# Kernel optimization log

Measured on AMD Instinct MI355X. Metric: run time of the kernel, lower is better.

## Reference

```python
import math
import functools
import jax
import jax.numpy as jnp
from jax import lax
import numpy as np

D_MODEL = 2048
BATCH = 4
SEQ = 4096
DEPTH = 2

GRID_W = 64
CTX_LEN = 256
CHUNK = 64
CONV_K = 3
N_MOD = 9
N_BRANCH = 3
D_FF = 11 * D_MODEL // 4
SSD_HEAD_DIM = 64
SSD_INNER = D_MODEL // 2
SSD_HEADS = SSD_INNER // SSD_HEAD_DIM
SSD_GROUPS = 4
SSD_HPG = SSD_HEADS // SSD_GROUPS
SSD_STATE = 64
SSD_XBC = SSD_INNER + 2 * SSD_GROUPS * SSD_STATE
ML_WIDTH = D_MODEL // 4
ML_HEADS = 4
ML_HEAD_DIM = ML_WIDTH // ML_HEADS
GLA_WIDTH = D_MODEL // 4
GLA_HEADS = 4
GLA_DV = GLA_WIDTH // GLA_HEADS
GLA_KEY_WIDTH = GLA_WIDTH // 2
GLA_DK = GLA_KEY_WIDTH // GLA_HEADS
GLA_RANK = 16
GLA_TAU = 16.0
DEEPNORM_ALPHA = (2 * DEPTH) ** 0.25
DEEPNORM_BETA = (8 * DEPTH) ** -0.25
EPS = 1e-5
IN_SIZES = (SSD_INNER, SSD_XBC, 2 * SSD_HEADS,
            ML_WIDTH, ML_WIDTH, ML_WIDTH, ML_WIDTH, 4 * ML_HEADS,
            GLA_KEY_WIDTH, GLA_KEY_WIDTH, GLA_WIDTH, GLA_WIDTH, 2 * GLA_RANK,
            N_BRANCH * D_MODEL)
IN_TOTAL = sum(IN_SIZES)


def _split(t, sizes):
    idx = [int(s) for s in np.cumsum(sizes)[:-1]]
    return jnp.split(t, idx, axis=-1)


def _chunks(t):
    return t.reshape(t.shape[0], t.shape[1] // CHUNK, CHUNK, *t.shape[2:])


def _causal_mask():
    return jnp.tril(jnp.ones((CHUNK, CHUNK), dtype=bool))


def layer_norm(x, g, b):
    xf = x.astype(jnp.float32)
    mu = jnp.mean(xf, axis=-1, keepdims=True)
    var = jnp.mean(jnp.square(xf - mu), axis=-1, keepdims=True)
    return ((xf - mu) * lax.rsqrt(var + EPS)).astype(x.dtype) * g + b


def group_norm(y, w, groups, center):
    shp = y.shape
    yf = y.astype(jnp.float32).reshape(*shp[:-1], groups, shp[-1] // groups)
    if center:
        yf = yf - jnp.mean(yf, axis=-1, keepdims=True)
    yf = yf * lax.rsqrt(jnp.mean(jnp.square(yf), axis=-1, keepdims=True) + EPS)
    return yf.reshape(shp).astype(y.dtype) * w


def swiglu(u, w_in, w_out):
    a, g = jnp.split(u @ w_in, 2, axis=-1)
    return (jax.nn.silu(g) * a) @ w_out


def short_conv(u, uc, w, b):
    bsz, T, ch = u.shape
    rows = T // GRID_W
    grid = u.reshape(bsz, rows, GRID_W, ch)
    y = lax.conv_general_dilated(grid, w[:, :, None, :], window_strides=(1, 1), padding='SAME',
                                 dimension_numbers=('NHWC', 'HWIO', 'NHWC'), feature_group_count=ch)
    yc = lax.conv_general_dilated(uc, w[1][:, None, :], window_strides=(1,), padding='SAME',
                                  dimension_numbers=('NWC', 'WIO', 'NWC'), feature_group_count=ch)
    return y.reshape(bsz, T, ch) + b, yc + b


def ssd_chunked(x, dt, bm, cm, state, need_out, a):
    out_dtype = x.dtype
    bsz, T = x.shape[:2]
    x, dt, bm, cm = (_chunks(t.astype(jnp.float32)) for t in (x, dt, bm, cm))
    acum = jnp.cumsum(dt * a, axis=2)
    a_end = acum[:, :, -1]
    w_end = jnp.exp(a_end[:, :, None] - acum) * dt
    s_loc = jnp.einsum('bclgn,bclgh,bclghp->bcghpn', bm, w_end, x)

    def step(h, inp):
        dec, s = inp
        return h * jnp.exp(dec)[..., None, None] + s, h

    h_fin, h_in = lax.scan(step, state, (jnp.moveaxis(a_end, 1, 0), jnp.moveaxis(s_loc, 1, 0)))
    if not need_out:
        return None, h_fin
    h_in = jnp.moveaxis(h_in, 0, 1)
    seg = acum[:, :, :, None] - acum[:, :, None, :]
    decay = jnp.exp(jnp.where(_causal_mask()[:, :, None, None], seg, -jnp.inf))
    cb = jnp.einsum('bclgn,bcsgn->bclsg', cm, bm)
    y = jnp.einsum('bclsg,bclsgh,bcsgh,bcsghp->bclghp', cb, decay, dt, x)
    y = y + jnp.einsum('bclgn,bcghpn,bclgh->bclghp', cm, h_in, jnp.exp(acum))
    return y.reshape(bsz, T, *y.shape[3:]).astype(out_dtype), h_fin


def mlstm_chunked(q, k, v, i_pre, f_pre, state, need_out):
    out_dtype = v.dtype
    bsz, T = v.shape[:2]
    q, k, v, ig, fg = (_chunks(t.astype(jnp.float32)) for t in (q, k, v, i_pre, f_pre))
    q = q * (ML_HEAD_DIM ** -0.5)
    b = jnp.cumsum(jax.nn.log_sigmoid(fg), axis=2)
    b_end = b[:, :, -1]
    a = b_end[:, :, None] - b + ig
    m_loc = jnp.max(a, axis=2)
    w = jnp.exp(a - m_loc[:, :, None])
    c_loc = jnp.einsum('bcjh,bcjhv,bcjhk->bchvk', w, v, k)
    n_loc = jnp.einsum('bcjh,bcjhk->bchk', w, k)

    def step(carry, inp):
        c_st, n_st, m_st = carry
        be, ml, cl, nl = inp
        m_new = jnp.maximum(be + m_st, ml)
        f_old = jnp.exp(be + m_st - m_new)
        f_new = jnp.exp(ml - m_new)
        new = (f_old[..., None, None] * c_st + f_new[..., None, None] * cl,
               f_old[..., None] * n_st + f_new[..., None] * nl,
               m_new)
        return new, carry

    fin, ent = lax.scan(step, state, tuple(jnp.moveaxis(t, 1, 0) for t in (b_end, m_loc, c_loc, n_loc)))
    if not need_out:
        return None, fin
    c_in, n_in, m_in = (jnp.moveaxis(t, 0, 1) for t in ent)
    dmat = b[:, :, :, None, :] - b[:, :, None, :, :] + ig[:, :, None, :, :]
    dmat = jnp.where(_causal_mask()[:, :, None], dmat, -jnp.inf)
    g = b + m_in[:, :, None, :]
    m_t = jnp.maximum(jnp.max(dmat, axis=3), g)
    s = jnp.exp(dmat - m_t[:, :, :, None, :]) * jnp.einsum('bcthk,bcjhk->bctjh', q, k)
    g_w = jnp.exp(g - m_t)
    num = jnp.einsum('bctjh,bcjhv->bcthv', s, v) + g_w[..., None] * jnp.einsum('bcthk,bchvk->bcthv', q, c_in)
    den = jnp.sum(s, axis=3) + g_w * jnp.einsum('bcthk,bchk->bcth', q, n_in)
    h = num / jnp.maximum(jnp.abs(den), jnp.exp(-m_t))[..., None]
    return h.reshape(bsz, T, *h.shape[3:]).astype(out_dtype), fin


def gla_chunked(q, k, v, log_a, state, need_out):
    out_dtype = v.dtype
    bsz, T = v.shape[:2]
    q, k, v, log_a = (_chunks(t.astype(jnp.float32)) for t in (q, k, v, log_a))
    q = q * (GLA_DK ** -0.5)
    b = jnp.cumsum(log_a, axis=2)
    b_end = b[:, :, -1]
    s_loc = jnp.einsum('bcjhk,bcjhv->bchkv', k * jnp.exp(b_end[:, :, None] - b), v)

    def step(s_st, inp):
        be, sl = inp
        return jnp.exp(be)[..., None] * s_st + sl, s_st

    s_fin, s_in = lax.scan(step, state, (jnp.moveaxis(b_end, 1, 0), jnp.moveaxis(s_loc, 1, 0)))
    if not need_out:
        return None, s_fin
    s_in = jnp.moveaxis(s_in, 0, 1)
    q_d = q * jnp.exp(b)
    k_d = k * jnp.exp(-b)
    att = jnp.where(_causal_mask(), jnp.einsum('bcthk,bcjhk->bchtj', q_d, k_d), 0.0)
    o = jnp.einsum('bchtj,bcjhv->bcthv', att, v) + jnp.einsum('bcthk,bchkv->bcthv', q_d, s_in)
    return o.reshape(bsz, T, *o.shape[3:]).astype(out_dtype), s_fin


def bidirectional(fn_f, fn_b, ctx_f, lat_f, ctx_b, lat_b, state0, need_ctx_out):
    rev = lambda ts: tuple(jnp.flip(t, axis=1) for t in ts)
    yc_f, s_f = fn_f(*ctx_f, state0, need_ctx_out)
    yl_f, _ = fn_f(*lat_f, s_f, True)
    yc_b, s_b = fn_b(*rev(ctx_b), state0, need_ctx_out)
    yl_b, _ = fn_b(*rev(lat_b), s_b, True)
    y_lat = yl_f + jnp.flip(yl_b, axis=1)
    y_ctx = (yc_f + jnp.flip(yc_b, axis=1)) if need_ctx_out else None
    return y_lat, y_ctx


def ssd_branch(lat, ctx, need_ctx_out, conv_w, conv_b, dt_bias, a_log, d_skip, norm_w, w_br):
    (z, xbc, dt), (zc, xbcc, dtc) = lat, ctx
    xbc, xbcc = short_conv(xbc, xbcc, conv_w, conv_b)

    def prep(t_xbc, t_dt):
        bsz, T = t_xbc.shape[:2]
        xs, bm, cm = _split(jax.nn.silu(t_xbc), (SSD_INNER, SSD_GROUPS * SSD_STATE, SSD_GROUPS * SSD_STATE))
        dts = jax.nn.softplus(t_dt.reshape(bsz, T, 2, SSD_GROUPS, SSD_HPG).astype(jnp.float32)
                              + dt_bias.reshape(2, SSD_GROUPS, SSD_HPG).astype(jnp.float32))
        return (xs.reshape(bsz, T, SSD_GROUPS, SSD_HPG, SSD_HEAD_DIM),
                bm.reshape(bsz, T, SSD_GROUPS, SSD_STATE),
                cm.reshape(bsz, T, SSD_GROUPS, SSD_STATE),
                dts[:, :, 0], dts[:, :, 1])

    xs, bm, cm, dt_f, dt_b = prep(xbc, dt)
    xsc, bmc, cmc, dtc_f, dtc_b = prep(xbcc, dtc)
    a = -jnp.exp(a_log.astype(jnp.float32)).reshape(2, SSD_GROUPS, SSD_HPG)
    state0 = jnp.zeros((xs.shape[0], SSD_GROUPS, SSD_HPG, SSD_HEAD_DIM, SSD_STATE), jnp.float32)
    y, yc = bidirectional(functools.partial(ssd_chunked, a=a[0]), functools.partial(ssd_chunked, a=a[1]),
                          (xsc, dtc_f, bmc, cmc), (xs, dt_f, bm, cm),
                          (xsc, dtc_b, bmc, cmc), (xs, dt_b, bm, cm), state0, need_ctx_out)

    def finish(yy, xx, zz):
        yy = (yy + d_skip.reshape(SSD_GROUPS, SSD_HPG, 1) * xx).reshape(zz.shape)
        return group_norm(yy * jax.nn.silu(zz), norm_w, SSD_GROUPS, False) @ w_br

    return finish(y, xs, z), (finish(yc, xsc, zc) if need_ctx_out else None)


def mlstm_branch(lat, ctx, need_ctx_out, conv_w, conv_b, gate_b, norm_w, w_br):
    (q, k, v, o, g), (qc, kc, vc, oc, gc) = lat, ctx
    qk, qkc = short_conv(jnp.concatenate([q, k], axis=-1), jnp.concatenate([qc, kc], axis=-1), conv_w, conv_b)

    def prep(t_qk, t_v, t_g):
        bsz, T = t_v.shape[:2]
        hq, hk = jnp.split(jax.nn.silu(t_qk), 2, axis=-1)
        hd = (bsz, T, ML_HEADS, ML_HEAD_DIM)
        gates = t_g.reshape(bsz, T, 2, 2, ML_HEADS) + gate_b
        return hq.reshape(hd), hk.reshape(hd), t_v.reshape(hd), gates

    hq, hk, hv, gt = prep(qk, v, g)
    hqc, hkc, hvc, gtc = prep(qkc, vc, gc)
    bsz = hq.shape[0]
    state0 = (jnp.zeros((bsz, ML_HEADS, ML_HEAD_DIM, ML_HEAD_DIM), jnp.float32),
              jnp.zeros((bsz, ML_HEADS, ML_HEAD_DIM), jnp.float32),
# ... rest of the reference not shown
```

## Files before the change

kernel.hip:

```cpp
#include <hip/hip_runtime.h>
#include <cstdio>
#include <cstdint>

#ifndef MK_PER_PHASE
#define MK_PER_PHASE 0
#endif
#ifndef PROBE
#define PROBE 0
#endif

namespace pg8 {
#define PG8_LAS __attribute__((address_space(3)))
typedef unsigned short bf16_t;
typedef short bf16x8 __attribute__((ext_vector_type(8)));
typedef float f32x4 __attribute__((ext_vector_type(4)));
typedef unsigned u32x4 __attribute__((ext_vector_type(4)));
constexpr int BM = 256, BK = 64, HALF = 128, HTB = HALF * BK * 2, STAGE_BYTES = 8 * HTB, NXCD = 8, WGM = 8;

__host__ __device__ __forceinline__ int lds_byte(int r, int c) { const int st = (r >> 4) * 2 + (c >> 5), rr = r & 15, cc = c & 31, ob = rr * 64 + cc * 2; return st * 1024 + (ob ^ (((ob >> 9) & 1) << 5)); }
__host__ __device__ __forceinline__ void stage_rc(int b, int& R, int& C) { const int st = b / 1024, sb = b % 1024, swz = sb ^ (((sb >> 9) & 1) << 5); R = (st >> 1) * 16 + swz / 64; C = (st & 1) * 32 + (swz % 64) / 2; }
__host__ __device__ __forceinline__ int perm32(int rho) { const int n = rho >> 4, i = rho & 15; return 8 * (i >> 2) + 4 * n + (i & 3); }

struct Unit { int pm, pn; };
struct Gemm { const bf16_t* A; const bf16_t* Bt; int M, N, K, lda, ldb; };
// ... 413 lines not shown
    __syncthreads();
    for (int i = F.tid; i < 5 * D; i += NWAVES * 64) { const int b = i / D, k = i % D; const float v = b < NB ? F.in[I_C][b * D + k] : F.in[I_CCTX][k]; ss[i] = silu_f(v); }
    __syncthreads();
    const int half = F.lane >> 5, cl = F.lane & 31;
    for (int unit = blockIdx.x; unit < 2 * (NMOD / 128); unit += F.G) {
        const int l = unit / (NMOD / 128), col0 = (unit % (NMOD / 128)) * 128;
        const float* wp = F.in[I_WMOD] + (size_t)l * D * NMOD + col0 + 4 * cl;
        f32x4 a0 = {0.f, 0.f, 0.f, 0.f}, a1 = a0, a2 = a0, a3 = a0, a4 = a0;
#pragma unroll 8
        for (int i = 0; i < 128; ++i) { const int k = 256 * F.wave + 2 * i + half; const f32x4 wv = *(const GAS f32x4*)(wp + (size_t)k * NMOD);
            a0 += ss[k] * wv; a1 += ss[D + k] * wv; a2 += ss[2 * D + k] * wv; a3 += ss[3 * D + k] * wv; a4 += ss[4 * D + k] * wv; }
#pragma unroll
        for (int j = 0; j < 4; ++j) { a0[j] += __shfl_xor(a0[j], 32); a1[j] += __shfl_xor(a1[j], 32); a2[j] += __shfl_xor(a2[j], 32); a3[j] += __shfl_xor(a3[j], 32); a4[j] += __shfl_xor(a4[j], 32); }
        if (F.lane < 32) { LAS f32x4* rp = (LAS f32x4*)(red + F.wave * 640) + cl; rp[0] = a0; rp[32] = a1; rp[64] = a2; rp[96] = a3; rp[128] = a4; }
        __syncthreads();
        for (int o = F.tid; o < 640; o += NWAVES * 64) { const int b = o / 128, cc = o % 128; float s = F.in[I_BMOD][l * NMOD + col0 + cc];
#pragma unroll
            for (int w = 0; w < 8; ++w) s += red[w * 640 + o];
            MOD[(size_t)(l * 5 + b) * NMOD + col0 + cc] = s; }
        __syncthreads();
    }
}
__device__ __forceinline__ void modulate_rows(Frame& F, int l, int k, int rows) {
    const float* MOD = (const float*)(F.ws + WS_MOD); bf16* U = (bf16*)(F.ws + WS_U);
    for (int r = F.gw; r < rows; r += F.NGW) {
        const int b = r < ML ? r / SEQ : NB;
        const float* hp = r < ML ? F.in[I_X] + (size_t)r * D : F.in[I_CTX] + (size_t)(r - ML) * D;
        const float* mA = MOD + (size_t)(l * 5 + b) * NMOD + (3 * k + 1) * D; const float* mB = MOD + (size_t)(l * 5 + b) * NMOD + (3 * k) * D;
#pragma unroll
        for (int j = 0; j < 8; ++j) { const int c = 4 * F.lane + 256 * j; const f32x4 h = *(const GAS f32x4*)(hp + c), a = *(const GAS f32x4*)(mA + c), bb = *(const GAS f32x4*)(mB + c);
            const f32x4 u = h * (1.0f + a) + bb; v2u w; w.x = pk2(u[0], u[1]); w.y = pk2(u[2], u[3]); *(GAS v2u*)(U + (size_t)r * D + c) = w; }
    }
}
__device__ __forceinline__ void ln_rows(Frame& F, int l, int k, float gate_scale, bool hin_input, int ln_idx, int lnx, int kn, bool write_u, bool final_out, int rows) {
    const float* MOD = (const float*)(F.ws + WS_MOD); bf16* U = (bf16*)(F.ws + WS_U); const bf16* Y = (const bf16*)(F.ws + WS_Y); float* H = (float*)(F.ws + WS_H);
    const float* lg = F.in[I_LNG] + (size_t)(l * 3 + ln_idx) * D; const float* lb = F.in[I_LNB] + (size_t)(l * 3 + ln_idx) * D;
    for (int r = F.gw; r < rows; r += F.NGW) {
        const int b = r < ML ? r / SEQ : NB;
        const float* hp = hin_input ? (r < ML ? F.in[I_X] + (size_t)r * D : F.in[I_CTX] + (size_t)(r - ML) * D) : H + (size_t)r * D;
        const float* mg = MOD + (size_t)(l * 5 + b) * NMOD + (3 * k + 2) * D;
        f32x4 t[8]; float s = 0.f;
#pragma unroll
        for (int j = 0; j < 8; ++j) { const int c = 4 * F.lane + 256 * j; const f32x4 h = *(const GAS f32x4*)(hp + c), g = *(const GAS f32x4*)(mg + c); const v2u yw = *(const GAS v2u*)(Y + (size_t)r * D + c);
            f32x4 y; y[0] = bflo(yw.x); y[1] = bfhi(yw.x); y[2] = bflo(yw.y); y[3] = bfhi(yw.y);
            t[j] = ALPHA * h + (gate_scale * g) * y; s += (t[j][0] + t[j][1]) + (t[j][2] + t[j][3]); }
        const float mean = wave_sum(s) * (1.f / D); float s2 = 0.f;
#pragma unroll
        for (int j = 0; j < 8; ++j) { t[j] = t[j] - mean; s2 += (t[j][0] * t[j][0] + t[j][1] * t[j][1]) + (t[j][2] * t[j][2] + t[j][3] * t[j][3]); }
        const float rstd = 1.f / sqrtf(wave_sum(s2) * (1.f / D) + EPS);
        const float* mA = MOD + (size_t)(lnx * 5 + b) * NMOD + (3 * kn + 1) * D; const float* mB = MOD + (size_t)(lnx * 5 + b) * NMOD + (3 * kn) * D;
#pragma unroll
        for (int j = 0; j < 8; ++j) { const int c = 4 * F.lane + 256 * j; const f32x4 g = *(const GAS f32x4*)(lg + c), be = *(const GAS f32x4*)(lb + c);
            const f32x4 o = t[j] * rstd * g + be;
            if (final_out) { if (r < ML) *(GAS f32x4*)(F.out + (size_t)r * D + c) = o; }
            else *(GAS f32x4*)(H + (size_t)r * D + c) = o;
            if (write_u) { const f32x4 a = *(const GAS f32x4*)(mA + c), bb = *(const GAS f32x4*)(mB + c); const f32x4 u = o * (1.0f + a) + bb;
                v2u w; w.x = pk2(u[0], u[1]); w.y = pk2(u[2], u[3]); *(GAS v2u*)(U + (size_t)r * D + c) = w; } }
    }
}
__device__ __forceinline__ void prep_phase(Frame& F, int l) {
    const bf16* P = (const bf16*)(F.ws + WS_BIG); bf16* CV = (bf16*)(F.ws + WS_CV); const float* PN = (const float*)(F.ws + WS_PN);
    const int gt = blockIdx.x * (NWAVES * 64) + F.tid, NT = F.G * NWAVES * 64;
    for (int it = gt; it < M * (CVW / 8); it += NT) {
        const int r = it / (CVW / 8), ch0 = (it % (CVW / 8)) * 8;
        const float* w9; const float* bs; int wst;
        if (ch0 < 1536) { w9 = F.in[I_SCW] + (size_t)l * 9 * 1536 + ch0; bs = F.in[I_SCB] + l * 1536 + ch0; wst = 1536; }
        else { w9 = F.in[I_MCW] + (size_t)l * 9 * 1024 + (ch0 - 1536); bs = F.in[I_MCB] + l * 1024 + (ch0 - 1536); wst = 1024; }
        f32x4 a0 = *(const GAS f32x4*)bs, a1 = *(const GAS f32x4*)(bs + 4);
        const bf16* pin = P + (size_t)r * NWIDE + PC_XBC + ch0;
        if (r < ML) { const int t = r % SEQ, gr = t >> 6, gc = t & 63;
#pragma unroll
            for (int dr = -1; dr <= 1; ++dr)
#pragma unroll
                for (int dc = -1; dc <= 1; ++dc) { if (gr + dr < 0 || gr + dr > 63 || gc + dc < 0 || gc + dc > 63) continue;
                    const v4u xv = *(const GAS v4u*)(pin + (ptrdiff_t)(dr * 64 + dc) * NWIDE); const float* wp = w9 + ((dr + 1) * 3 + (dc + 1)) * wst; const f32x4 w0 = *(const GAS f32x4*)wp, w1 = *(const GAS f32x4*)(wp + 4);
                    a0[0] += bflo(xv.x) * w0[0]; a0[1] += bfhi(xv.x) * w0[1]; a0[2] += bflo(xv.y) * w0[2]; a0[3] += bfhi(xv.y) * w0[3];
                    a1[0] += bflo(xv.z) * w1[0]; a1[1] += bfhi(xv.z) * w1[1]; a1[2] += bflo(xv.w) * w1[2]; a1[3] += bfhi(xv.w) * w1[3]; }
        } else { const int t = (r - ML) % CTXL;
#pragma unroll
            for (int dc = -1; dc <= 1; ++dc) { if (t + dc < 0 || t + dc >= CTXL) continue;
                const v4u xv = *(const GAS v4u*)(pin + (ptrdiff_t)dc * NWIDE); const float* wp = w9 + (3 + (dc + 1)) * wst; const f32x4 w0 = *(const GAS f32x4*)wp, w1 = *(const GAS f32x4*)(wp + 4);
                a0[0] += bflo(xv.x) * w0[0]; a0[1] += bfhi(xv.x) * w0[1]; a0[2] += bflo(xv.y) * w0[2]; a0[3] += bfhi(xv.y) * w0[3];
                a1[0] += bflo(xv.z) * w1[0]; a1[1] += bfhi(xv.z) * w1[1]; a1[2] += bflo(xv.w) * w1[2]; a1[3] += bfhi(xv.w) * w1[3]; }
        }
        v4u o; o.x = pk2(silu_f(a0[0]), silu_f(a0[1])); o.y = pk2(silu_f(a0[2]), silu_f(a0[3])); o.z = pk2(silu_f(a1[0]), silu_f(a1[1])); o.w = pk2(silu_f(a1[2]), silu_f(a1[3]));
        *(GAS v4u*)(CV + (size_t)r * CVW + ch0) = o;
    }
    float* DT = (float*)(F.ws + WS_DT); float* DA = (float*)(F.ws + WS_DA); float* MLG = (float*)(F.ws + WS_MLG); float* GD = (float*)(F.ws + WS_GD);
    for (int it = gt; it < M * 512; it += NT) {
        const int r = it >> 9, c = it & 511;
        const float* pn = PN + (size_t)r * 256;
        { const int d = c >> 8, j = c & 255; const float* w2 = F.in[I_GW2] + (size_t)(l * 2 + d) * 16 * 256 + j; float z = F.in[I_GB2][(l * 2 + d) * 256 + j];
          const f32x4 l0 = *(const GAS f32x4*)(pn + 32 + d * 16), l1 = *(const GAS f32x4*)(pn + 36 + d * 16), l2 = *(const GAS f32x4*)(pn + 40 + d * 16), l3 = *(const GAS f32x4*)(pn + 44 + d * 16);
#pragma unroll
          for (int q = 0; q < 4; ++q) { z += l0[q] * w2[q * 256]; z += l1[q] * w2[(4 + q) * 256]; z += l2[q] * w2[(8 + q) * 256]; z += l3[q] * w2[(12 + q) * 256]; }
          const float ls = fminf(z, 0.f) - log1pf(__expf(-fabsf(z)));
          GD[(size_t)r * 512 + c] = ls * (1.0f / 16.0f); }
        if (c < 32) { const float dt = softplus_f(pn[c] + F.in[I_SDTB][l * 32 + c]); DT[(size_t)r * 32 + c] = dt; }
        else if (c < 48) { const int i = c - 32; const float g = pn[64 + i] + F.in[I_MGB][l * 16 + i];
            MLG[(size_t)r * 16 + i] = ((i >> 2) & 1) ? (fminf(g, 0.f) - log1pf(__expf(-fabsf(g)))) : g; }
    }
    (void)DA;
}
#define LBAR() do { asm volatile("s_waitcnt lgkmcnt(0)" ::: "memory"); __builtin_amdgcn_s_barrier(); asm volatile("" ::: "memory"); } while (0)
typedef float f32x16 __attribute__((ext_vector_type(16)));
typedef short bf16x8v __attribute__((ext_vector_type(8)));
__device__ __forceinline__ void unpack8(const v4u w, float (&o)[8]) { o[0] = bflo(w.x); o[1] = bfhi(w.x); o[2] = bflo(w.y); o[3] = bfhi(w.y); o[4] = bflo(w.z); o[5] = bfhi(w.z); o[6] = bflo(w.w); o[7] = bfhi(w.w); }
template <int KS> __device__ __forceinline__ void mma_tile(f32x16& acc, const LAS unsigned char* A, int sa, int rA, const LAS unsigned char* B, int sb, int rB, int r, int h) {
#pragma unroll
    for (int s = 0; s < KS; ++s) { const int kb = (16 * s + 8 * h) * 2;
        const bf16x8v a = *(const LAS bf16x8v*)(A + (rA + r) * sa + kb), b = *(const LAS bf16x8v*)(B + (rB + r) * sb + kb);
        acc = __builtin_amdgcn_mfma_f32_32x32x16_bf16(a, b, acc, 0, 0, 0); }
}
__device__ __forceinline__ void store_tile_T(const f32x16& acc, LAS unsigned char* img, int stride, int row0, int k0, int r, int h) {
#pragma unroll
    for (int g = 0; g < 4; ++g) { v2u w; w.x = pk2(acc[4 * g], acc[4 * g + 1]); w.y = pk2(acc[4 * g + 2], acc[4 * g + 3]);
        *(LAS v2u*)(img + (row0 + r) * stride + (k0 + 8 * g + 4 * h) * 2) = w; }
}
__device__ __forceinline__ float wave_incl_scan(float v, int lane) {
#pragma unroll
    for (int o = 1; o < 64; o <<= 1) { const float t = __shfl_up(v, o); if (lane >= o) v += t; }
    return v;
}
__device__ __forceinline__ int scan_chunk_row0(int b, int d, int c) {
    if (c < CTXL / 64) return ML + b * CTXL + 64 * (d ? CTXL / 64 - 1 - c : c);
    const int lc = c - CTXL / 64; return b * SEQ + 64 * (d ? SEQ / 64 - 1 - lc : lc);
}
template <int KIND> __device__ __forceinline__ void scan_chunked(Frame& F, int l, int task) {
    constexpr int DK = KIND == 1 ? 128 : 64, NVT = KIND == 0 ? 2 : (KIND == 1 ? 5 : 4), DVR = KIND == 0 ? 64 : 128, NKT = DK / 32;
    constexpr int NST = NKT * NVT, NOT = 2 * NVT, ST_PW = (NST + 7) / 8, OT_PW = (NOT + 7) / 8;
    constexpr int SQ = (DK + 8) * 2, SJ = 144;
    constexpr int O_QA = 0, O_KA = O_QA + 64 * SQ, O_VT = O_KA + 64 * SQ, O_KET = O_VT + NVT * 32 * SJ, O_AIM = O_KET + DK * SJ, O_STI = O_AIM + 64 * SJ, O_TAB = O_STI + NVT * 32 * SQ;
    constexpr int O_BC = O_TAB + 2048;
    static_assert(O_TAB + 2048 + (KIND == 2 ? 16384 + 2048 : 0) <= RING_BYTES, "scan LDS");
    LAS unsigned char* L = F.lds;
// ... 182 lines not shown
            *(GAS v2u*)(ABR + (size_t)r * D + c) = o; }
#pragma unroll
        for (int j = 0; j < 4; ++j) { const int cl = 256 * (j & 1) + 4 * F.lane, c = (j < 2 ? 1024 : 1536) + cl;
            const f32x4 ya = *(const GAS f32x4*)(Y0 + (size_t)r * D + c), yb = *(const GAS f32x4*)(Y1 + (size_t)r * D + c);
            const v2u gw = *(const GAS v2u*)(P + (size_t)r * NWIDE + (j < 2 ? PC_MO : PC_GR) + cl);
            f32x4 y = ya + yb;
            if (j < 2) { const int hd_ = cl >> 7; const float d0 = fmaxf(fabsf(DEN0[(size_t)r * 4 + hd_]), 1.0f), d1 = fmaxf(fabsf(DEN1[(size_t)r * 4 + hd_]), 1.0f); y = ya / d0 + yb / d1; }
            if (j < 2) { y[0] *= sigm_f(bflo(gw.x)); y[1] *= sigm_f(bfhi(gw.x)); y[2] *= sigm_f(bflo(gw.y)); y[3] *= sigm_f(bfhi(gw.y)); }
            const float mean = half_sum((y[0] + y[1]) + (y[2] + y[3])) * (1.f / 128.f); y = y - mean;
            const float var = half_sum((y[0] * y[0] + y[1] * y[1]) + (y[2] * y[2] + y[3] * y[3])) * (1.f / 128.f); const float rs = 1.f / sqrtf(var + EPS);
            const f32x4 w = *(const GAS f32x4*)((j < 2 ? mnw : gnw) + cl); y = y * rs * w;
            if (j >= 2) { y[0] *= silu_f(bflo(gw.x)); y[1] *= silu_f(bfhi(gw.x)); y[2] *= silu_f(bflo(gw.y)); y[3] *= silu_f(bfhi(gw.y)); }
            v2u o; o.x = pk2(y[0], y[1]); o.y = pk2(y[2], y[3]); *(GAS v2u*)(ABR + (size_t)r * D + c) = o; }
    }
}

constexpr int PH_PER_LAYER = 13, N_PHASES = 2 + PH_PER_LAYER * DEPTH;
__global__ void __launch_bounds__(NWAVES * 64, 2) mk_fwd(Args args) {
    extern __shared__ __attribute__((aligned(16))) unsigned char lds_[];
    LAS unsigned char* lds = (LAS unsigned char*)lds_;
    volatile LAS unsigned* MISC = (volatile LAS unsigned*)(lds + MISC_OFF);
    for (int u = threadIdx.x; u < (LDS_BYTES - LDSCTL_OFF) / 4; u += NWAVES * 64) ((LAS unsigned*)(lds + LDSCTL_OFF))[u] = 0u;
    __syncthreads();
    XcdBarrier bar; bar.bar = (unsigned*)(args.ws + WS_CTL) + CW_BAR; bar.x = 0; bar.st = nullptr;
    if (!MK_PER_PHASE) bar = xcd_barrier_post((unsigned*)(args.ws + WS_CTL) + CW_BAR, MISC + 8);
    const int lo = args.ph_lo, hi = args.ph_hi;
#define IN(k) (lo <= (k) && (k) < hi)
#define SEAM(k) do { if (IN(k) && IN((k) + 1)) xcd_barrier(bar); } while (0)
#define GEMM_CALL(EPI, Aptr, Bptr, Mr, Nn, Kk, LDA, LDB, ...) do { pg8::Gemm g{Aptr, Bptr, Mr, Nn, Kk, LDA, LDB}; pg8::StaticOrder S; S.init(Mr, Nn, F.G, (int)blockIdx.x); EPI E{__VA_ARGS__}; \
        pg8::gemm_phase<EPI, pg8::StaticOrder, PG8_ALIGN, PG8_SP2>(F.lds + RING_OFF, g, S, E); } while (0)
#define REP(bit) for (int rep_ = 0; rep_ < ((PROBE & (bit)) ? 2 : 1); ++rep_)
#define WSP(T, off) ((T*)(F.ws + (off)))

    if (IN(0)) { REP(8) { Frame F = mkframe(lds); mod_phase(F); convert_weights(F, 0); } } SEAM(0);
    if (IN(1)) { Frame F = mkframe(lds); modulate_rows(F, 0, 0, M); } SEAM(1);
    for (int l = 0; l < DEPTH; ++l) {
        const int pb = 2 + PH_PER_LAYER * l;
        const bool lastl = (l == DEPTH - 1);
        const int Mtail = lastl ? ML : M;
        if (IN(pb + 0)) REP(2) { Frame F = mkframe(lds); GEMM_CALL(pg8::EpiSwiGLU, WSP(bf16, WS_U), WSP(bf16, WS_WB + WB_FIN), M, NFF, D, D, D, WSP(bf16, WS_BIG), DFF); } SEAM(pb + 0);
        if (IN(pb + 1)) REP(2) { Frame F = mkframe(lds); GEMM_CALL(pg8::EpiBf16, WSP(bf16, WS_BIG), WSP(bf16, WS_WB + WB_FOUT), M, D, DFF, DFF, DFF, WSP(bf16, WS_Y), D); } SEAM(pb + 1);
        if (IN(pb + 2)) { Frame F = mkframe(lds); ln_rows(F, l, 0, 0.5f, l == 0, 0, l, 1, true, false, M); } SEAM(pb + 2);
        if (IN(pb + 3)) REP(2) { Frame F = mkframe(lds); GEMM_CALL(pg8::EpiInProj, WSP(bf16, WS_U), WSP(bf16, WS_WB + WB_WIN), M, NIN, D, D, D, WSP(bf16, WS_BIG), NWIDE, WSP(float, WS_PN), NWIDE / 256); } SEAM(pb + 3);
        if (IN(pb + 4)) REP(4) { Frame F = mkframe(lds); prep_phase(F, l); } SEAM(pb + 4);
        if (IN(pb + 5)) REP(1) { Frame F = mkframe(lds); scan_phase(F, l); } SEAM(pb + 5);
        if (IN(pb + 6)) REP(4) { Frame F = mkframe(lds); finish_phase(F, l, Mtail); } SEAM(pb + 6);
        if (IN(pb + 7)) REP(2) {
            { Frame F = mkframe(lds); const float* mb = F.in[I_MERGEB] + (size_t)l * 3 * D;
              GEMM_CALL(pg8::EpiBranch<0>, WSP(bf16, WS_U), WSP(bf16, WS_WB + WB_BRS), Mtail, D, 1024, D, 1024, WSP(bf16, WS_BIG) + PC_GATE, NWIDE, mb, WSP(float, WS_YS), WSP(bf16, WS_CV), D); }
            { Frame F = mkframe(lds); const float* mb = F.in[I_MERGEB] + (size_t)l * 3 * D + D;
              GEMM_CALL(pg8::EpiBranch<1>, WSP(bf16, WS_U) + 1024, WSP(bf16, WS_WB + WB_BRM), Mtail, D, 512, D, 512, WSP(bf16, WS_BIG) + PC_GATE + D, NWIDE, mb, WSP(float, WS_YS), WSP(bf16, WS_CV), D); }
            { Frame F = mkframe(lds); const float* mb = F.in[I_MERGEB] + (size_t)l * 3 * D + 2 * D;
              GEMM_CALL(pg8::EpiBranch<2>, WSP(bf16, WS_U) + 1536, WSP(bf16, WS_WB + WB_BRG), Mtail, D, 512, D, 512, WSP(bf16, WS_BIG) + PC_GATE + 2 * D, NWIDE, mb, WSP(float, WS_YS), WSP(bf16, WS_CV), D); }
        } SEAM(pb + 7);
        if (IN(pb + 8)) REP(2) { Frame F = mkframe(lds); GEMM_CALL(pg8::EpiBf16, WSP(bf16, WS_CV), WSP(bf16, WS_WB + WB_OUT), Mtail, D, D, D, D, WSP(bf16, WS_Y), D); } SEAM(pb + 8);
        if (IN(pb + 9)) { Frame F = mkframe(lds); ln_rows(F, l, 1, 1.0f, false, 1, l, 2, true, false, Mtail); } SEAM(pb + 9);
        if (IN(pb + 10)) REP(2) { Frame F = mkframe(lds); GEMM_CALL(pg8::EpiSwiGLU, WSP(bf16, WS_U), WSP(bf16, WS_WB + WB_FIN) + (size_t)NFF * D, Mtail, NFF, D, D, D, WSP(bf16, WS_BIG), DFF); } SEAM(pb + 10);
        if (IN(pb + 11)) REP(2) { Frame F = mkframe(lds); GEMM_CALL(pg8::EpiBf16, WSP(bf16, WS_BIG), WSP(bf16, WS_WB + WB_FOUT) + (size_t)D * DFF, Mtail, D, DFF, DFF, DFF, WSP(bf16, WS_Y), D); } SEAM(pb + 11);
        if (IN(pb + 12)) { Frame F = mkframe(lds); ln_rows(F, l, 2, 0.5f, false, 2, lastl ? l : l + 1, 0, !lastl, lastl, Mtail);
            if (!lastl) REP(8) convert_weights(F, l + 1); } SEAM(pb + 12);
    }
#undef IN
#undef SEAM
}

extern "C" void kernel_launch(void* const* d_in, const int* in_sizes, int n_in, void* d_out, int out_size, void* d_ws, size_t ws_size, hipStream_t stream) {
    static int grid = 0;
    if (grid == 0) {
        if (n_in != 29 || in_sizes[0] != ML * D || out_size != ML * D || ws_size < WS_END) { fprintf(stderr, "kernel_launch: unexpected shapes (n_in %d, out %d, ws %zu, need %zu); nothing launched\n", n_in, out_size, ws_size, (size_t)WS_END); grid = -1; return; }
        int dev = 0, cus = 0, per_cu = 0;
        if (hipGetDevice(&dev) != hipSuccess || hipDeviceGetAttribute(&cus, hipDeviceAttributeMultiprocessorCount, dev) != hipSuccess) { fprintf(stderr, "kernel_launch: device query failed\n"); grid = -1; return; }
        if (hipFuncSetAttribute((const void*)mk_fwd, hipFuncAttributeMaxDynamicSharedMemorySize, LDS_BYTES) != hipSuccess) { fprintf(stderr, "kernel_launch: hipFuncSetAttribute failed\n"); grid = -1; return; }
        if (hipOccupancyMaxActiveBlocksPerMultiprocessor(&per_cu, (const void*)mk_fwd, NWAVES * 64, LDS_BYTES) != hipSuccess || per_cu < 1)
            fprintf(stderr, "kernel_launch: note: occupancy query reports %d workgroups per CU\n", per_cu);
        (void)hipGetLastError();
        grid = cus;
    }
    if (grid < 0) return;
    if (hipMemsetAsync((char*)d_ws + WS_CTL, 0, CTL_ZERO_BYTES, stream) != hipSuccess) { fprintf(stderr, "kernel_launch: memset failed\n"); return; }
    Args a{};
    for (int i = 0; i < 29; ++i) a.in[i] = (const float*)d_in[i];
    a.out = (float*)d_out; a.ws = (unsigned char*)d_ws;
#if MK_PER_PHASE
    for (int ph = 0; ph < N_PHASES; ++ph) { a.ph_lo = ph; a.ph_hi = ph + 1; hipLaunchKernelGGL(mk_fwd, dim3(grid), dim3(NWAVES * 64), LDS_BYTES, stream, a); }
#else
    a.ph_lo = 0; a.ph_hi = N_PHASES;
    hipLaunchKernelGGL(mk_fwd, dim3(grid), dim3(NWAVES * 64), LDS_BYTES, stream, a);
#endif
    const hipError_t le = hipPeekAtLastError();
    if (le != hipSuccess) fprintf(stderr, "kernel_launch: launch failed: %s\n", hipGetErrorName(le));
}
```

Baseline: 9.508 ms.

## Restructure prep and LN phases for register weight reuse and two-row ILP

The depthwise conv in prep_phase now keeps its 9-tap weights in registers and walks rows per XCD slice with a fixed channel group per thread, instead of reloading weights for every element. The gate/dt part keeps its 16 projection weights in registers, assigns one row per block, and prefetches the next row's inputs. ln_rows handles two rows per wave per iteration so that loads overlap. The probe machinery gains dummy repeat modes, which add code but are disabled by default.

After: 9.176 ms. 1.04x faster.

```diff
diff --git a/kernel.hip b/kernel.hip
--- a/kernel.hip
+++ b/kernel.hip
@@ -469,75 +469,102 @@
             const f32x4 u = h * (1.0f + a) + bb; v2u w; w.x = pk2(u[0], u[1]); w.y = pk2(u[2], u[3]); *(GAS v2u*)(U + (size_t)r * D + c) = w; }
     }
 }
-__device__ __forceinline__ void ln_rows(Frame& F, int l, int k, float gate_scale, bool hin_input, int ln_idx, int lnx, int kn, bool write_u, bool final_out, int rows) {
-    const float* MOD = (const float*)(F.ws + WS_MOD); bf16* U = (bf16*)(F.ws + WS_U); const bf16* Y = (const bf16*)(F.ws + WS_Y); float* H = (float*)(F.ws + WS_H);
+__device__ __forceinline__ void ln_rows(Frame& F, int l, int k, float gate_scale, bool hin_input, int ln_idx, int lnx, int kn, bool write_u, bool final_out, int rows, bool dummy = false) {
+    const float* MOD = (const float*)(F.ws + WS_MOD); bf16* U = (bf16*)(F.ws + (dummy ? WS_YS + 136 * MiB : WS_U)); const bf16* Y = (const bf16*)(F.ws + WS_Y); const float* H = (const float*)(F.ws + WS_H); float* HO = (float*)(F.ws + (dummy ? WS_YS : WS_H));
     const float* lg = F.in[I_LNG] + (size_t)(l * 3 + ln_idx) * D; const float* lb = F.in[I_LNB] + (size_t)(l * 3 + ln_idx) * D;
-    for (int r = F.gw; r < rows; r += F.NGW) {
-        const int b = r < ML ? r / SEQ : NB;
-        const float* hp = hin_input ? (r < ML ? F.in[I_X] + (size_t)r * D : F.in[I_CTX] + (size_t)(r - ML) * D) : H + (size_t)r * D;
-        const float* mg = MOD + (size_t)(l * 5 + b) * NMOD + (3 * k + 2) * D;
-        f32x4 t[8]; float s = 0.f;
-#pragma unroll
-        for (int j = 0; j < 8; ++j) { const int c = 4 * F.lane + 256 * j; const f32x4 h = *(const GAS f32x4*)(hp + c), g = *(const GAS f32x4*)(mg + c); const v2u yw = *(const GAS v2u*)(Y + (size_t)r * D + c);
-            f32x4 y; y[0] = bflo(yw.x); y[1] = bfhi(yw.x); y[2] = bflo(yw.y); y[3] = bfhi(yw.y);
-            t[j] = ALPHA * h + (gate_scale * g) * y; s += (t[j][0] + t[j][1]) + (t[j][2] + t[j][3]); }
-        const float mean = wave_sum(s) * (1.f / D); float s2 = 0.f;
-#pragma unroll
-        for (int j = 0; j < 8; ++j) { t[j] = t[j] - mean; s2 += (t[j][0] * t[j][0] + t[j][1] * t[j][1]) + (t[j][2] * t[j][2] + t[j][3] * t[j][3]); }
-        const float rstd = 1.f / sqrtf(wave_sum(s2) * (1.f / D) + EPS);
-        const float* mA = MOD + (size_t)(lnx * 5 + b) * NMOD + (3 * kn + 1) * D; const float* mB = MOD + (size_t)(lnx * 5 + b) * NMOD + (3 * kn) * D;
-#pragma unroll
-        for (int j = 0; j < 8; ++j) { const int c = 4 * F.lane + 256 * j; const f32x4 g = *(const GAS f32x4*)(lg + c), be = *(const GAS f32x4*)(lb + c);
-            const f32x4 o = t[j] * rstd * g + be;
-            if (final_out) { if (r < ML) *(GAS f32x4*)(F.out + (size_t)r * D + c) = o; }
-            else *(GAS f32x4*)(H + (size_t)r * D + c) = o;
-            if (write_u) { const f32x4 a = *(const GAS f32x4*)(mA + c), bb = *(const GAS f32x4*)(mB + c); const f32x4 u = o * (1.0f + a) + bb;
-                v2u w; w.x = pk2(u[0], u[1]); w.y = pk2(u[2], u[3]); *(GAS v2u*)(U + (size_t)r * D + c) = w; } }
-    }
-}
-__device__ __forceinline__ void prep_phase(Frame& F, int l) {
+    for (int rr = F.gw; rr < rows; rr += 2 * F.NGW) {
+        f32x4 t[2][8]; float s[2] = {0.f, 0.f}; int rw[2], bw[2];
+#pragma unroll
+        for (int q = 0; q < 2; ++q) { const int r = rr + q * F.NGW; rw[q] = r; const int rc = r < rows ? r : rr; const int b = rc < ML ? rc / SEQ : NB; bw[q] = b;
+            const float* hp = hin_input ? (rc < ML ? F.in[I_X] + (size_t)rc * D : F.in[I_CTX] + (size_t)(rc - ML) * D) : H + (size_t)rc * D;
+            const float* mg = MOD + (size_t)(l * 5 + b) * NMOD + (3 * k + 2) * D;
+#pragma unroll
+            for (int j = 0; j < 8; ++j) { const int c = 4 * F.lane + 256 * j; const f32x4 h = *(const GAS f32x4*)(hp + c), g = *(const GAS f32x4*)(mg + c); const v2u yw = *(const GAS v2u*)(Y + (size_t)rc * D + c);
+                f32x4 y; y[0] = bflo(yw.x); y[1] = bfhi(yw.x); y[2] = bflo(yw.y); y[3] = bfhi(yw.y);
+                t[q][j] = ALPHA * h + (gate_scale * g) * y; s[q] += (t[q][j][0] + t[q][j][1]) + (t[q][j][2] + t[q][j][3]); } }
+#pragma unroll
+        for (int q = 0; q < 2; ++q) { const int r = rw[q]; if (r >= rows) continue; const int b = bw[q];
+            const float mean = wave_sum(s[q]) * (1.f / D); float s2 = 0.f;
+#pragma unroll
+            for (int j = 0; j < 8; ++j) { t[q][j] = t[q][j] - mean; s2 += (t[q][j][0] * t[q][j][0] + t[q][j][1] * t[q][j][1]) + (t[q][j][2] * t[q][j][2] + t[q][j][3] * t[q][j][3]); }
+            const float rstd = 1.f / sqrtf(wave_sum(s2) * (1.f / D) + EPS);
+            const float* mA = MOD + (size_t)(lnx * 5 + b) * NMOD + (3 * kn + 1) * D; const float* mB = MOD + (size_t)(lnx * 5 + b) * NMOD + (3 * kn) * D;
+#pragma unroll
+            for (int j = 0; j < 8; ++j) { const int c = 4 * F.lane + 256 * j; const f32x4 g = *(const GAS f32x4*)(lg + c), be = *(const GAS f32x4*)(lb + c);
+                const f32x4 o = t[q][j] * rstd * g + be;
+                if (final_out && !dummy) { if (r < ML) *(GAS f32x4*)(F.out + (size_t)r * D + c) = o; }
+                else *(GAS f32x4*)(HO + (size_t)r * D + c) = o;
+                if (write_u) { const f32x4 a = *(const GAS f32x4*)(mA + c), bb = *(const GAS f32x4*)(mB + c); const f32x4 u = o * (1.0f + a) + bb;
+                    v2u w; w.x = pk2(u[0], u[1]); w.y = pk2(u[2], u[3]); *(GAS v2u*)(U + (size_t)r * D + c) = w; } } }
+    }
+}
+__device__ __forceinline__ void prep_phase(Frame& F, int l, int mode = 3) {
     const bf16* P = (const bf16*)(F.ws + WS_BIG); bf16* CV = (bf16*)(F.ws + WS_CV); const float* PN = (const float*)(F.ws + WS_PN);
     const int gt = blockIdx.x * (NWAVES * 64) + F.tid, NT = F.G * NWAVES * 64;
-    for (int it = gt; it < M * (CVW / 8); it += NT) {
-        const int r = it / (CVW / 8), ch0 = (it % (CVW / 8)) * 8;
-        const float* w9; const float* bs; int wst;
-        if (ch0 < 1536) { w9 = F.in[I_SCW] + (size_t)l * 9 * 1536 + ch0; bs = F.in[I_SCB] + l * 1536 + ch0; wst = 1536; }
-        else { w9 = F.in[I_MCW] + (size_t)l * 9 * 1024 + (ch0 - 1536); bs = F.in[I_MCB] + l * 1024 + (ch0 - 1536); wst = 1024; }
-        f32x4 a0 = *(const GAS f32x4*)bs, a1 = *(const GAS f32x4*)(bs + 4);
-        const bf16* pin = P + (size_t)r * NWIDE + PC_XBC + ch0;
-        if (r < ML) { const int t = r % SEQ, gr = t >> 6, gc = t & 63;
-#pragma unroll
-            for (int dr = -1; dr <= 1; ++dr)
-#pragma unroll
-                for (int dc = -1; dc <= 1; ++dc) { if (gr + dr < 0 || gr + dr > 63 || gc + dc < 0 || gc + dc > 63) continue;
-                    const v4u xv = *(const GAS v4u*)(pin + (ptrdiff_t)(dr * 64 + dc) * NWIDE); const float* wp = w9 + ((dr + 1) * 3 + (dc + 1)) * wst; const f32x4 w0 = *(const GAS f32x4*)wp, w1 = *(const GAS f32x4*)(wp + 4);
-                    a0[0] += bflo(xv.x) * w0[0]; a0[1] += bfhi(xv.x) * w0[1]; a0[2] += bflo(xv.y) * w0[2]; a0[3] += bfhi(xv.y) * w0[3];
-                    a1[0] += bflo(xv.z) * w1[0]; a1[1] += bfhi(xv.z) * w1[1]; a1[2] += bflo(xv.w) * w1[2]; a1[3] += bfhi(xv.w) * w1[3]; }
-        } else { const int t = (r - ML) % CTXL;
-#pragma unroll
-            for (int dc = -1; dc <= 1; ++dc) { if (t + dc < 0 || t + dc >= CTXL) continue;
-                const v4u xv = *(const GAS v4u*)(pin + (ptrdiff_t)dc * NWIDE); const float* wp = w9 + (3 + (dc + 1)) * wst; const f32x4 w0 = *(const GAS f32x4*)wp, w1 = *(const GAS f32x4*)(wp + 4);
-                a0[0] += bflo(xv.x) * w0[0]; a0[1] += bfhi(xv.x) * w0[1]; a0[2] += bflo(xv.y) * w0[2]; a0[3] += bfhi(xv.y) * w0[3];
-                a1[0] += bflo(xv.z) * w1[0]; a1[1] += bfhi(xv.z) * w1[1]; a1[2] += bflo(xv.w) * w1[2]; a1[3] += bfhi(xv.w) * w1[3]; }
+    if (mode & 1) {
+        constexpr int NCG = CVW / 8;
+        const int nx = (F.G % 8 == 0) ? 8 : 1, wpx = F.G / nx, xcd = (int)blockIdx.x % nx, wix = (int)blockIdx.x / nx;
+        const int RS = (wpx * NWAVES * 64) / NCG;
+        const int lt = wix * (NWAVES * 64) + F.tid, cg = lt % NCG, ch0 = cg * 8;
+        const int rows_x = (M + nx - 1) / nx, rlo = xcd * rows_x, rhi = (rlo + rows_x < M) ? rlo + rows_x : M;
+        const int rbeg = rlo + lt / NCG;
+        if (lt / NCG < RS) {
+            const float* w9; const float* bs; int wst;
+            if (ch0 < 1536) { w9 = F.in[I_SCW] + (size_t)l * 9 * 1536 + ch0; bs = F.in[I_SCB] + l * 1536 + ch0; wst = 1536; }
+            else { w9 = F.in[I_MCW] + (size_t)l * 9 * 1024 + (ch0 - 1536); bs = F.in[I_MCB] + l * 1024 + (ch0 - 1536); wst = 1024; }
+            f32x4 wa[9], wb[9];
+#pragma unroll
+            for (int t9 = 0; t9 < 9; ++t9) { wa[t9] = *(const GAS f32x4*)(w9 + t9 * wst); wb[t9] = *(const GAS f32x4*)(w9 + t9 * wst + 4); }
+            const f32x4 b0 = *(const GAS f32x4*)bs, b1 = *(const GAS f32x4*)(bs + 4);
+            for (int r = rbeg; r < rhi; r += RS) {
+                f32x4 a0 = b0, a1 = b1;
+                const bf16* pin = P + (size_t)r * NWIDE + PC_XBC + ch0;
+                if (r < ML) { const int t = r % SEQ, gr = t >> 6, gc = t & 63;
+#pragma unroll
+                    for (int dr = -1; dr <= 1; ++dr)
+#pragma unroll
+                        for (int dc = -1; dc <= 1; ++dc) { if (gr + dr < 0 || gr + dr > 63 || gc + dc < 0 || gc + dc > 63) continue;
+                            const v4u xv = *(const GAS v4u*)(pin + (ptrdiff_t)(dr * 64 + dc) * NWIDE); const f32x4 w0 = wa[(dr + 1) * 3 + (dc + 1)], w1 = wb[(dr + 1) * 3 + (dc + 1)];
+                            a0[0] += bflo(xv.x) * w0[0]; a0[1] += bfhi(xv.x) * w0[1]; a0[2] += bflo(xv.y) * w0[2]; a0[3] += bfhi(xv.y) * w0[3];
+                            a1[0] += bflo(xv.z) * w1[0]; a1[1] += bfhi(xv.z) * w1[1]; a1[2] += bflo(xv.w) * w1[2]; a1[3] += bfhi(xv.w) * w1[3]; }
+                } else { const int t = (r - ML) % CTXL;
+#pragma unroll
+                    for (int dc = -1; dc <= 1; ++dc) { if (t + dc < 0 || t + dc >= CTXL) continue;
+                        const v4u xv = *(const GAS v4u*)(pin + (ptrdiff_t)dc * NWIDE); const f32x4 w0 = wa[3 + (dc + 1)], w1 = wb[3 + (dc + 1)];
+                        a0[0] += bflo(xv.x) * w0[0]; a0[1] += bfhi(xv.x) * w0[1]; a0[2] += bflo(xv.y) * w0[2]; a0[3] += bfhi(xv.y) * w0[3];
+                        a1[0] += bflo(xv.z) * w1[0]; a1[1] += bfhi(xv.z) * w1[1]; a1[2] += bflo(xv.w) * w1[2]; a1[3] += bfhi(xv.w) * w1[3]; }
+                }
+                v4u o; o.x = pk2(silu_f(a0[0]), silu_f(a0[1])); o.y = pk2(silu_f(a0[2]), silu_f(a0[3])); o.z = pk2(silu_f(a1[0]), silu_f(a1[1])); o.w = pk2(silu_f(a1[2]), silu_f(a1[3]));
+                *(GAS v4u*)(CV + (size_t)r * CVW + ch0) = o;
+            }
         }
-        v4u o; o.x = pk2(silu_f(a0[0]), silu_f(a0[1])); o.y = pk2(silu_f(a0[2]), silu_f(a0[3])); o.z = pk2(silu_f(a1[0]), silu_f(a1[1])); o.w = pk2(silu_f(a1[2]), silu_f(a1[3]));
-        *(GAS v4u*)(CV + (size_t)r * CVW + ch0) = o;
     }
     float* DT = (float*)(F.ws + WS_DT); float* DA = (float*)(F.ws + WS_DA); float* MLG = (float*)(F.ws + WS_MLG); float* GD = (float*)(F.ws + WS_GD);
-    for (int it = gt; it < M * 512; it += NT) {
-        const int r = it >> 9, c = it & 511;
-        const float* pn = PN + (size_t)r * 256;
-        { const int d = c >> 8, j = c & 255; const float* w2 = F.in[I_GW2] + (size_t)(l * 2 + d) * 16 * 256 + j; float z = F.in[I_GB2][(l * 2 + d) * 256 + j];
-          const f32x4 l0 = *(const GAS f32x4*)(pn + 32 + d * 16), l1 = *(const GAS f32x4*)(pn + 36 + d * 16), l2 = *(const GAS f32x4*)(pn + 40 + d * 16), l3 = *(const GAS f32x4*)(pn + 44 + d * 16);
-#pragma unroll
-          for (int q = 0; q < 4; ++q) { z += l0[q] * w2[q * 256]; z += l1[q] * w2[(4 + q) * 256]; z += l2[q] * w2[(8 + q) * 256]; z += l3[q] * w2[(12 + q) * 256]; }
-          const float ls = fminf(z, 0.f) - log1pf(__expf(-fabsf(z)));
-          GD[(size_t)r * 512 + c] = ls * (1.0f / 16.0f); }
-        if (c < 32) { const float dt = softplus_f(pn[c] + F.in[I_SDTB][l * 32 + c]); DT[(size_t)r * 32 + c] = dt; }
-        else if (c < 48) { const int i = c - 32; const float g = pn[64 + i] + F.in[I_MGB][l * 16 + i];
-            MLG[(size_t)r * 16 + i] = ((i >> 2) & 1) ? (fminf(g, 0.f) - log1pf(__expf(-fabsf(g)))) : g; }
-    }
-    (void)DA;
+    if (mode & 2) {
+        const int c = F.tid, d = c >> 8, j = c & 255;
+        const float* w2 = F.in[I_GW2] + (size_t)(l * 2 + d) * 16 * 256 + j; const float b2 = F.in[I_GB2][(l * 2 + d) * 256 + j];
+        float w2r[16];
+#pragma unroll
+        for (int q = 0; q < 16; ++q) w2r[q] = w2[q * 256];
+        const float cb = c < 32 ? F.in[I_SDTB][l * 32 + c] : (c < 48 ? F.in[I_MGB][l * 16 + (c - 32)] : 0.f);
+        const int pc = c < 32 ? c : (c < 48 ? 64 + (c - 32) : 0);
+        int r = blockIdx.x;
+        f32x4 n0, n1, n2, n3; float ns = 0.f;
+        if (r < M) { const float* pn = PN + (size_t)r * 256; n0 = *(const GAS f32x4*)(pn + 32 + d * 16); n1 = *(const GAS f32x4*)(pn + 36 + d * 16); n2 = *(const GAS f32x4*)(pn + 40 + d * 16); n3 = *(const GAS f32x4*)(pn + 44 + d * 16); ns = pn[pc]; }
+        for (; r < M; r += F.G) {
+            const f32x4 l0 = n0, l1 = n1, l2 = n2, l3 = n3; const float sv = ns;
+            const int rn = r + F.G;
+            if (rn < M) { const float* pn = PN + (size_t)rn * 256; n0 = *(const GAS f32x4*)(pn + 32 + d * 16); n1 = *(const GAS f32x4*)(pn + 36 + d * 16); n2 = *(const GAS f32x4*)(pn + 40 + d * 16); n3 = *(const GAS f32x4*)(pn + 44 + d * 16); ns = pn[pc]; }
+            float z = b2;
+#pragma unroll
+            for (int q = 0; q < 4; ++q) { z += l0[q] * w2r[q]; z += l1[q] * w2r[4 + q]; z += l2[q] * w2r[8 + q]; z += l3[q] * w2r[12 + q]; }
+            const float ls = fminf(z, 0.f) - __logf(1.0f + __expf(-fabsf(z)));
+            GD[(size_t)r * 512 + c] = ls * (1.0f / 16.0f);
+            if (c < 32) DT[(size_t)r * 32 + c] = softplus_f(sv + cb);
+            else if (c < 48) { const int i = c - 32; const float g = sv + cb;
+                MLG[(size_t)r * 16 + i] = ((i >> 2) & 1) ? (fminf(g, 0.f) - log1pf(__expf(-fabsf(g)))) : g; }
+        }
+    }
 }
 #define LBAR() do { asm volatile("s_waitcnt lgkmcnt(0)" ::: "memory"); __builtin_amdgcn_s_barrier(); asm volatile("" ::: "memory"); } while (0)
 typedef float f32x16 __attribute__((ext_vector_type(16)));
@@ -786,20 +813,20 @@
 #define REP(bit) for (int rep_ = 0; rep_ < ((PROBE & (bit)) ? 2 : 1); ++rep_)
 #define WSP(T, off) ((T*)(F.ws + (off)))
 
-    if (IN(0)) { REP(8) { Frame F = mkframe(lds); mod_phase(F); convert_weights(F, 0); } } SEAM(0);
+    if (IN(0)) { REP(128) { Frame F = mkframe(lds); mod_phase(F); } REP(8) { Frame F = mkframe(lds); convert_weights(F, 0); __syncthreads(); } } SEAM(0);
     if (IN(1)) { Frame F = mkframe(lds); modulate_rows(F, 0, 0, M); } SEAM(1);
     for (int l = 0; l < DEPTH; ++l) {
         const int pb = 2 + PH_PER_LAYER * l;
         const bool lastl = (l == DEPTH - 1);
         const int Mtail = lastl ? ML : M;
-        if (IN(pb + 0)) REP(2) { Frame F = mkframe(lds); GEMM_CALL(pg8::EpiSwiGLU, WSP(bf16, WS_U), WSP(bf16, WS_WB + WB_FIN), M, NFF, D, D, D, WSP(bf16, WS_BIG), DFF); } SEAM(pb + 0);
-        if (IN(pb + 1)) REP(2) { Frame F = mkframe(lds); GEMM_CALL(pg8::EpiBf16, WSP(bf16, WS_BIG), WSP(bf16, WS_WB + WB_FOUT), M, D, DFF, DFF, DFF, WSP(bf16, WS_Y), D); } SEAM(pb + 1);
-        if (IN(pb + 2)) { Frame F = mkframe(lds); ln_rows(F, l, 0, 0.5f, l == 0, 0, l, 1, true, false, M); } SEAM(pb + 2);
-        if (IN(pb + 3)) REP(2) { Frame F = mkframe(lds); GEMM_CALL(pg8::EpiInProj, WSP(bf16, WS_U), WSP(bf16, WS_WB + WB_WIN), M, NIN, D, D, D, WSP(bf16, WS_BIG), NWIDE, WSP(float, WS_PN), NWIDE / 256); } SEAM(pb + 3);
-        if (IN(pb + 4)) REP(4) { Frame F = mkframe(lds); prep_phase(F, l); } SEAM(pb + 4);
+        if (IN(pb + 0)) REP(256) { Frame F = mkframe(lds); GEMM_CALL(pg8::EpiSwiGLU, WSP(bf16, WS_U), WSP(bf16, WS_WB + WB_FIN), M, NFF, D, D, D, WSP(bf16, WS_BIG), DFF); } SEAM(pb + 0);
+        if (IN(pb + 1)) REP(512) { Frame F = mkframe(lds); GEMM_CALL(pg8::EpiBf16, WSP(bf16, WS_BIG), WSP(bf16, WS_WB + WB_FOUT), M, D, DFF, DFF, DFF, WSP(bf16, WS_Y), D); } SEAM(pb + 1);
+        if (IN(pb + 2)) { if (PROBE & 16) { Frame F = mkframe(lds); ln_rows(F, l, 0, 0.5f, l == 0, 0, l, 1, true, false, M, true); } Frame F = mkframe(lds); ln_rows(F, l, 0, 0.5f, l == 0, 0, l, 1, true, false, M); } SEAM(pb + 2);
+        if (IN(pb + 3)) REP(1024) { Frame F = mkframe(lds); GEMM_CALL(pg8::EpiInProj, WSP(bf16, WS_U), WSP(bf16, WS_WB + WB_WIN), M, NIN, D, D, D, WSP(bf16, WS_BIG), NWIDE, WSP(float, WS_PN), NWIDE / 256); } SEAM(pb + 3);
+        if (IN(pb + 4)) { if (PROBE & 4) { Frame F = mkframe(lds); prep_phase(F, l, 1); } if (PROBE & 32) { Frame F = mkframe(lds); prep_phase(F, l, 2); } Frame F = mkframe(lds); prep_phase(F, l); } SEAM(pb + 4);
         if (IN(pb + 5)) REP(1) { Frame F = mkframe(lds); scan_phase(F, l); } SEAM(pb + 5);
-        if (IN(pb + 6)) REP(4) { Frame F = mkframe(lds); finish_phase(F, l, Mtail); } SEAM(pb + 6);
-        if (IN(pb + 7)) REP(2) {
+        if (IN(pb + 6)) REP(64) { Frame F = mkframe(lds); finish_phase(F, l, Mtail); } SEAM(pb + 6);
+        if (IN(pb + 7)) REP(2048) {
             { Frame F = mkframe(lds); const float* mb = F.in[I_MERGEB] + (size_t)l * 3 * D;
               GEMM_CALL(pg8::EpiBranch<0>, WSP(bf16, WS_U), WSP(bf16, WS_WB + WB_BRS), Mtail, D, 1024, D, 1024, WSP(bf16, WS_BIG) + PC_GATE, NWIDE, mb, WSP(float, WS_YS), WSP(bf16, WS_CV), D); }
             { Frame F = mkframe(lds); const float* mb = F.in[I_MERGEB] + (size_t)l * 3 * D + D;
@@ -807,12 +834,12 @@
             { Frame F = mkframe(lds); const float* mb = F.in[I_MERGEB] + (size_t)l * 3 * D + 2 * D;
               GEMM_CALL(pg8::EpiBranch<2>, WSP(bf16, WS_U) + 1536, WSP(bf16, WS_WB + WB_BRG), Mtail, D, 512, D, 512, WSP(bf16, WS_BIG) + PC_GATE + 2 * D, NWIDE, mb, WSP(float, WS_YS), WSP(bf16, WS_CV), D); }
         } SEAM(pb + 7);
-        if (IN(pb + 8)) REP(2) { Frame F = mkframe(lds); GEMM_CALL(pg8::EpiBf16, WSP(bf16, WS_CV), WSP(bf16, WS_WB + WB_OUT), Mtail, D, D, D, D, WSP(bf16, WS_Y), D); } SEAM(pb + 8);
-        if (IN(pb + 9)) { Frame F = mkframe(lds); ln_rows(F, l, 1, 1.0f, false, 1, l, 2, true, false, Mtail); } SEAM(pb + 9);
-        if (IN(pb + 10)) REP(2) { Frame F = mkframe(lds); GEMM_CALL(pg8::EpiSwiGLU, WSP(bf16, WS_U), WSP(bf16, WS_WB + WB_FIN) + (size_t)NFF * D, Mtail, NFF, D, D, D, WSP(bf16, WS_BIG), DFF); } SEAM(pb + 10);
-        if (IN(pb + 11)) REP(2) { Frame F = mkframe(lds); GEMM_CALL(pg8::EpiBf16, WSP(bf16, WS_BIG), WSP(bf16, WS_WB + WB_FOUT) + (size_t)D * DFF, Mtail, D, DFF, DFF, DFF, WSP(bf16, WS_Y), D); } SEAM(pb + 11);
-        if (IN(pb + 12)) { Frame F = mkframe(lds); ln_rows(F, l, 2, 0.5f, false, 2, lastl ? l : l + 1, 0, !lastl, lastl, Mtail);
-            if (!lastl) REP(8) convert_weights(F, l + 1); } SEAM(pb + 12);
+        if (IN(pb + 8)) REP(4096) { Frame F = mkframe(lds); GEMM_CALL(pg8::EpiBf16, WSP(bf16, WS_CV), WSP(bf16, WS_WB + WB_OUT), Mtail, D, D, D, D, WSP(bf16, WS_Y), D); } SEAM(pb + 8);
+        if (IN(pb + 9)) { if (PROBE & 16) { Frame F = mkframe(lds); ln_rows(F, l, 1, 1.0f, false, 1, l, 2, true, false, Mtail, true); } Frame F = mkframe(lds); ln_rows(F, l, 1, 1.0f, false, 1, l, 2, true, false, Mtail); } SEAM(pb + 9);
+        if (IN(pb + 10)) REP(256) { Frame F = mkframe(lds); GEMM_CALL(pg8::EpiSwiGLU, WSP(bf16, WS_U), WSP(bf16, WS_WB + WB_FIN) + (size_t)NFF * D, Mtail, NFF, D, D, D, WSP(bf16, WS_BIG), DFF); } SEAM(pb + 10);
+        if (IN(pb + 11)) REP(512) { Frame F = mkframe(lds); GEMM_CALL(pg8::EpiBf16, WSP(bf16, WS_BIG), WSP(bf16, WS_WB + WB_FOUT) + (size_t)D * DFF, Mtail, D, DFF, DFF, DFF, WSP(bf16, WS_Y), D); } SEAM(pb + 11);
+        if (IN(pb + 12)) { if (PROBE & 16) { Frame F = mkframe(lds); ln_rows(F, l, 2, 0.5f, false, 2, lastl ? l : l + 1, 0, !lastl, lastl, Mtail, true); } Frame F = mkframe(lds); ln_rows(F, l, 2, 0.5f, false, 2, lastl ? l : l + 1, 0, !lastl, lastl, Mtail);
+            if (!lastl) REP(8) { convert_weights(F, l + 1); __syncthreads(); } } SEAM(pb + 12);
     }
 #undef IN
 #undef SEAM
```
